# Performance work log

Measured on AMD Instinct MI355X. Metric: run time of the kernel, lower is better.

## Reference

```python
import math
import jax
import jax.numpy as jnp
from jax import lax

D_MODEL = 1024
BATCH = 8
SEQ = 2048
DEPTH = 2

GRID_W = 64
CTX_LEN = 256
N_MIXERS = 2
N_MLA_LAYERS = (DEPTH + N_MIXERS - 1) // N_MIXERS
N_S5_LAYERS = DEPTH // N_MIXERS
EPS = 1e-6

MLA_HEADS = 16
QK_NOPE_DIM = 64
QK_ROPE_DIM = 32
V_HEAD_DIM = 64
Q_LORA_RANK = 256
KV_LORA_RANK = 128
MLA_WIDTH = MLA_HEADS * V_HEAD_DIM
QK_DIM = QK_NOPE_DIM + QK_ROPE_DIM
SOFTMAX_SCALE = QK_DIM ** -0.5
ROPE_THETA = 10000.0
Q_BLOCK = 128
MLA_IN_WIDTH = Q_LORA_RANK + KV_LORA_RANK + QK_ROPE_DIM + MLA_WIDTH

S5_WIDTH = D_MODEL
S5_GROUP = 16
S5_GROUPS = S5_WIDTH // S5_GROUP
S5_STATE = 64
DT_MIN = 0.001
DT_MAX = 0.1


def rmsnorm(x, g):
    xf = x.astype(jnp.float32)
    y = xf * lax.rsqrt(jnp.mean(xf * xf, axis=-1, keepdims=True) + EPS)
    return (y * g.astype(jnp.float32)).astype(x.dtype)


def grid_positions(L):
    rows = L // GRID_W
    row = jnp.repeat(jnp.arange(rows, dtype=jnp.int32), GRID_W)
    col = jnp.tile(jnp.arange(GRID_W, dtype=jnp.int32), rows)
    return row, col


def rope_1d(x, pos):
    d = x.shape[-1]
    inv = 1.0 / (ROPE_THETA ** (jnp.arange(0, d, 2, dtype=jnp.float32) / d))
    ang = pos.astype(jnp.float32)[:, None] * inv[None, :]
    cos = jnp.cos(ang)[:, None, :].astype(x.dtype)
    sin = jnp.sin(ang)[:, None, :].astype(x.dtype)
    x1, x2 = x[..., : d // 2], x[..., d // 2:]
    return jnp.concatenate([x1 * cos - x2 * sin, x1 * sin + x2 * cos], axis=-1)


def axial_rope(x, row, col):
    h = x.shape[-1] // 2
    return jnp.concatenate([rope_1d(x[..., :h], row), rope_1d(x[..., h:], col)], axis=-1)


def mla_project(h, w_in, q_norm, w_uq, kv_norm, w_ukv):
    B_, L, _ = h.shape
    p = h @ w_in
    o1 = Q_LORA_RANK
    o2 = o1 + KV_LORA_RANK
    o3 = o2 + QK_ROPE_DIM
    cq, ckv, kr, z = p[..., :o1], p[..., o1:o2], p[..., o2:o3], p[..., o3:]
    q = (rmsnorm(cq, q_norm) @ w_uq).reshape(B_, L, MLA_HEADS, QK_DIM)
    kv = (rmsnorm(ckv, kv_norm) @ w_ukv).reshape(B_, L, MLA_HEADS, QK_NOPE_DIM + V_HEAD_DIM)
    q_nope, q_rope = q[..., :QK_NOPE_DIM], q[..., QK_NOPE_DIM:]
    k_nope, v = kv[..., :QK_NOPE_DIM], kv[..., QK_NOPE_DIM:]
    return q_nope, q_rope, k_nope, kr[:, :, None, :], v, z


def mla_keys(k_nope, kr):
    kr_b = jnp.broadcast_to(kr, k_nope.shape[:-1] + (QK_ROPE_DIM,))
    return jnp.concatenate([k_nope, kr_b], axis=-1)


def attend(q, k, v):
    s = jnp.einsum('bqhd,bkhd->bhqk', q.astype(jnp.float32), k.astype(jnp.float32)) * SOFTMAX_SCALE
    p = jax.nn.softmax(s, axis=-1)
    return jnp.einsum('bhqk,bkhd->bqhd', p, v.astype(jnp.float32)).astype(v.dtype)


def mla_mixer(h_lat, h_ctx, need_ctx, w_in, q_norm, w_uq, kv_norm, w_ukv, w_out):
    B_, L, _ = h_lat.shape
    Lc = h_ctx.shape[1]
    row, col = grid_positions(L)
    qn_l, qr_l, kn_l, kr_l, v_l, z_l = mla_project(h_lat, w_in, q_norm, w_uq, kv_norm, w_ukv)
    qn_c, qr_c, kn_c, kr_c, v_c, z_c = mla_project(h_ctx, w_in, q_norm, w_uq, kv_norm, w_ukv)
    q_lat = jnp.concatenate([qn_l, axial_rope(qr_l, row, col)], axis=-1)
    k_lat = mla_keys(kn_l, axial_rope(kr_l, row, col))
    k_ctx = mla_keys(kn_c, kr_c)
    k_all = jnp.concatenate([k_ctx, k_lat], axis=1)
    v_all = jnp.concatenate([v_c, v_l], axis=1)
    nb = L // Q_BLOCK
    qb = jnp.transpose(q_lat.reshape(B_, nb, Q_BLOCK, MLA_HEADS, QK_DIM), (1, 0, 2, 3, 4))
    ob = lax.map(lambda qq: attend(qq, k_all, v_all), qb)
    o_lat = jnp.transpose(ob, (1, 0, 2, 3, 4)).reshape(B_, L, MLA_WIDTH)
    out_lat = (o_lat * jax.nn.silu(z_l)) @ w_out
    out_ctx = None
    if need_ctx:
        q_ctx = jnp.concatenate([qn_c, qr_c], axis=-1)
        o_ctx = attend(q_ctx, k_ctx, v_c).reshape(B_, Lc, MLA_WIDTH)
        out_ctx = (o_ctx * jax.nn.silu(z_c)) @ w_out
    return out_lat, out_ctx


def s5_discretise(a_re, a_im, log_step, b_re, b_im):
    dt = jnp.exp(log_step.astype(jnp.float32))[:, None]
    ar = a_re.astype(jnp.float32)
    ai = a_im.astype(jnp.float32)
    mag = jnp.exp(ar * dt)
    lb_re = mag * jnp.cos(ai * dt)
    lb_im = mag * jnp.sin(ai * dt)
    den = ar * ar + ai * ai
    nr = lb_re - 1.0
    f_re = ((nr * ar + lb_im * ai) / den)[..., None]
    f_im = ((lb_im * ar - nr * ai) / den)[..., None]
    br = b_re.astype(jnp.float32)
    bi = b_im.astype(jnp.float32)
    bb_re = f_re * br - f_im * bi
    bb_im = f_re * bi + f_im * br
    return lb_re, lb_im, bb_re, bb_im


def linear_recurrence_combine(e1, e2):
    a1r, a1i, b1r, b1i = e1
    a2r, a2i, b2r, b2i = e2
    return (a2r * a1r - a2i * a1i,
            a2r * a1i + a2i * a1r,
            a2r * b1r - a2i * b1i + b2r,
            a2r * b1i + a2i * b1r + b2i)


def s5_scan(u, disc, c_re, c_im, s0, reverse):
    lb_re, lb_im, bb_re, bb_im = disc
    L = u.shape[1]
    bu_re = jnp.einsum('blgc,gpc->blgp', u, bb_re)
    bu_im = jnp.einsum('blgc,gpc->blgp', u, bb_im)
    if s0 is not None:
        s0r, s0i = s0
        idx = L - 1 if reverse else 0
        bu_re = bu_re.at[:, idx].add(lb_re * s0r - lb_im * s0i)
        bu_im = bu_im.at[:, idx].add(lb_re * s0i + lb_im * s0r)
    a_re = jnp.broadcast_to(lb_re, (1, L) + lb_re.shape)
    a_im = jnp.broadcast_to(lb_im, (1, L) + lb_im.shape)
    _, _, s_re, s_im = lax.associative_scan(
        linear_recurrence_combine, (a_re, a_im, bu_re, bu_im), reverse=reverse, axis=1)
    y = (jnp.einsum('blgp,gcp->blgc', s_re, c_re.astype(jnp.float32))
         - jnp.einsum('blgp,gcp->blgc', s_im, c_im.astype(jnp.float32)))
    fin = (s_re[:, 0], s_im[:, 0]) if reverse else (s_re[:, -1], s_im[:, -1])
    return y, fin


def s5_finish(y_ssm, u, z, d, w_glu, b_glu, w_out):
    B_, L, _ = u.shape
    y = y_ssm.reshape(B_, L, S5_WIDTH) + d.astype(jnp.float32) * u.astype(jnp.float32)
    y = jax.nn.gelu(y).astype(u.dtype)
    y = y * jax.nn.sigmoid(y @ w_glu + b_glu)
    return (y * jax.nn.silu(z)) @ w_out


def s5_mixer(h_lat, h_ctx, need_ctx, w_in, a_re, a_im, log_step, b_re, b_im, c_re, c_im,
             d, w_glu, b_glu, w_out):
    B_, L, _ = h_lat.shape
    Lc = h_ctx.shape[1]
    p_l = h_lat @ w_in
    p_c = h_ctx @ w_in
    u_l, z_l = p_l[..., :S5_WIDTH], p_l[..., S5_WIDTH:]
    u_c, z_c = p_c[..., :S5_WIDTH], p_c[..., S5_WIDTH:]
    g_l = u_l.astype(jnp.float32).reshape(B_, L, S5_GROUPS, S5_GROUP)
    g_c = u_c.astype(jnp.float32).reshape(B_, Lc, S5_GROUPS, S5_GROUP)
    y_l = jnp.zeros_like(g_l)
    y_c = jnp.zeros_like(g_c)
    for k, rev in enumerate((False, True)):
        disc = s5_discretise(a_re[k], a_im[k], log_step[k], b_re[k], b_im[k])
        yc_k, s_fin = s5_scan(g_c, disc, c_re[k], c_im[k], None, rev)
        yl_k, _ = s5_scan(g_l, disc, c_re[k], c_im[k], s_fin, rev)
        y_l = y_l + yl_k
        y_c = y_c + yc_k
    out_lat = s5_finish(y_l, u_l, z_l, d, w_glu, b_glu, w_out)
    out_ctx = s5_finish(y_c, u_c, z_c, d, w_glu, b_glu, w_out) if need_ctx else None
    return out_lat, out_ctx


def setup_inputs(seed: int = 0) -> dict:
    key = jax.random.key(seed)
    ks = jax.random.split(key, 32)

    def nrm(k, shape, scale):
        return jax.random.normal(k, shape, jnp.float32) * scale

    D, E = D_MODEL, MLA_WIDTH
    G, P, CH = S5_GROUPS, S5_STATE, S5_GROUP
    a_im_base = jnp.pi * jnp.arange(P, dtype=jnp.float32)
    return {
        'x': nrm(ks[0], (BATCH, SEQ, D), 1.0),
        'c': nrm(ks[1], (BATCH, D), 1.0),
        'ctx': nrm(ks[2], (BATCH, CTX_LEN, D), 1.0),
        'c_ctx': nrm(ks[3], (D,), 1.0),
        'ada_w': nrm(ks[4], (DEPTH, D, 3 * D), 0.5 * D ** -0.5),
        'ada_b': nrm(ks[5], (DEPTH, 3 * D), 0.01),
        'norm_g': 1.0 + nrm(ks[6], (DEPTH, D), 0.01),
        'mla_w_in': nrm(ks[7], (N_MLA_LAYERS, D, MLA_IN_WIDTH), D ** -0.5),
        'mla_q_norm': 1.0 + nrm(ks[8], (N_MLA_LAYERS, Q_LORA_RANK), 0.01),
        'mla_w_uq': nrm(ks[9], (N_MLA_LAYERS, Q_LORA_RANK, MLA_HEADS * QK_DIM), Q_LORA_RANK ** -0.5),
        'mla_kv_norm': 1.0 + nrm(ks[10], (N_MLA_LAYERS, KV_LORA_RANK), 0.01),
        'mla_w_ukv': nrm(ks[11], (N_MLA_LAYERS, KV_LORA_RANK, MLA_HEADS * (QK_NOPE_DIM + V_HEAD_DIM)),
                         KV_LORA_RANK ** -0.5),
        'mla_w_out': nrm(ks[12], (N_MLA_LAYERS, E, D), E ** -0.5),
        's5_w_in': nrm(ks[13], (N_S5_LAYERS, D, 2 * S5_WIDTH), D ** -0.5),
        's5_a_re': -0.5 + nrm(ks[14], (N_S5_LAYERS, 2, G, P), 0.01),
        's5_a_im': a_im_base + nrm(ks[15], (N_S5_LAYERS, 2, G, P), 0.01),
        's5_log_step': jax.random.uniform(ks[16], (N_S5_LAYERS, 2, G), jnp.float32,
                                          math.log(DT_MIN), math.log(DT_MAX)),
        's5_b_re': nrm(ks[17], (N_S5_LAYERS, 2, G, P, CH), (2 * CH) ** -0.5),
        's5_b_im': nrm(ks[18], (N_S5_LAYERS, 2, G, P, CH), (2 * CH) ** -0.5),
        's5_c_re': nrm(ks[19], (N_S5_LAYERS, 2, G, CH, P), P ** -0.5),
        's5_c_im': nrm(ks[20], (N_S5_LAYERS, 2, G, CH, P), P ** -0.5),
        's5_d': nrm(ks[21], (N_S5_LAYERS, S5_WIDTH), 1.0),
        's5_w_glu': nrm(ks[22], (N_S5_LAYERS, S5_WIDTH, S5_WIDTH), S5_WIDTH ** -0.5),
# ... rest of the reference not shown
```

## Files before the change

kernel.hip:

```cpp
#include <hip/hip_runtime.h>
#include <hip/hip_cooperative_groups.h>
#include <cstdio>
namespace cg = cooperative_groups;
#ifndef DUP
#define DUP 0
#endif
#ifndef USE_NAIVE
#define USE_NAIVE 0
#endif
#ifndef SINGLE_LAUNCH
#define SINGLE_LAUNCH 1
#endif

#define DI __device__ __forceinline__
typedef unsigned short bfr;

constexpr int D = 1024, NB = 8, SEQ = 2048, LC = 256, LALL = 2304;
constexpr int TOK = NB * LALL;
constexpr int NLAT = NB * SEQ;
constexpr int NH = 16, DQK = 96, DV = 64;
constexpr int NIN0 = 1440, NIN1 = 2048;
constexpr float EPS = 1e-6f;
constexpr float QSCALE = 0.10206207261596577f * 1.4426950408889634f;
constexpr int TC = 32;
constexpr int NCH = LALL / TC;
constexpr int NCHL = SEQ / TC;

enum { I_X = 0, I_C, I_CTX, I_CCTX, I_ADAW, I_ADAB, I_NORMG, I_WIN0, I_QNORM, I_WUQ, I_KVNORM, I_WUKV, I_WOUT0,
       I_WIN1, I_ARE, I_AIM, I_LOGSTEP, I_BRE, I_BIM, I_CRE, I_CIM, I_S5D, I_WGLU, I_BGLU, I_WOUT1, I_FINALG, N_INPUTS };

constexpr size_t al256(size_t x) { return (x + 255) & ~(size_t)255; }
constexpr size_t O_WT_IN0 = 0;
constexpr size_t O_WT_UQ = O_WT_IN0 + al256((size_t)NIN0 * 1024 * 2);
constexpr size_t O_WT_UKV = O_WT_UQ + al256((size_t)1536 * 256 * 2);
constexpr size_t O_WT_OUT0 = O_WT_UKV + al256((size_t)2048 * 128 * 2);
constexpr size_t O_WT_IN1 = O_WT_OUT0 + al256((size_t)1024 * 1024 * 2);
constexpr size_t O_WT_GLU = O_WT_IN1 + al256((size_t)2048 * 1024 * 2);
constexpr size_t O_WT_OUT1 = O_WT_GLU + al256((size_t)1024 * 1024 * 2);
constexpr size_t O_MOD = O_WT_OUT1 + al256((size_t)1024 * 1024 * 2);
constexpr size_t O_RS0 = O_MOD + al256((size_t)2 * 9 * 3072 * 4);
constexpr size_t O_PART1 = O_RS0 + al256((size_t)TOK * 4);
constexpr size_t O_PART2 = O_PART1 + al256((size_t)16 * TOK * 4);
constexpr size_t O_X1CTX = O_PART2 + al256((size_t)16 * NLAT * 4);
constexpr size_t O_KTAB = O_X1CTX + al256((size_t)NB * LC * 1024 * 4);
constexpr size_t O_WST = O_KTAB + al256((size_t)64 * 63 * 256 * 2);
constexpr size_t O_VOP = O_WST + al256((size_t)64 * 256 * 512 * 2);
constexpr size_t O_BAR = O_VOP + al256((size_t)64 * 512 * 256 * 2);
constexpr size_t BAR_BYTES = 3456 * 4;
constexpr size_t O_LAYER = O_BAR + al256(BAR_BYTES);
constexpr size_t O_PC = O_LAYER;
constexpr size_t O_SZ0 = O_PC + al256((size_t)TOK * 384 * 2);
constexpr size_t O_K = O_SZ0 + al256((size_t)TOK * 1024 * 2);
constexpr size_t O_VT = O_K + al256((size_t)NB * NH * LALL * DQK * 2);
constexpr size_t O_OG = O_VT + al256((size_t)NB * NH * DV * LALL * 2);
constexpr size_t O_END0 = O_OG + al256((size_t)TOK * 1024 * 2);
constexpr size_t O_U2 = O_LAYER;
constexpr size_t O_SZ1 = O_U2 + al256((size_t)64 * TOK * 16 * 2);
constexpr size_t O_SLOC = O_SZ1 + al256((size_t)NLAT * 1024 * 2);
constexpr size_t O_SIN = O_SLOC + al256((size_t)64 * (NB * NCH) * 256 * 4);
constexpr size_t O_YG = O_SIN + al256((size_t)64 * (NB * NCHL) * 256 * 2);
constexpr size_t O_END1 = O_YG + al256((size_t)NLAT * 1024 * 2);
constexpr size_t O_Y2 = O_SLOC;
constexpr size_t WS_NEED = (O_END0 > O_END1 ? O_END0 : O_END1);
static_assert(WS_NEED <= (size_t)256 * 1024 * 1024, "workspace too large");
static_assert((size_t)NB * NH * LALL * DQK * 2 <= (size_t)NLAT * 1024 * 4, "Q does not fit d_out");

struct Params {
  const float* in[N_INPUTS];
  float* out;
  char* ws;
  int prog[32];
  int nprog;
  int pad;
};

DI bfr f2bf(float x) {
  unsigned u = __float_as_uint(x);
  u += 0x7fffu + ((u >> 16) & 1u);
  return (bfr)(u >> 16);
}
DI int opaque_tid() {
  int t = threadIdx.x;
  asm volatile("" : "+v"(t));
  return t;
}
DI float bf2f(bfr b) { return __uint_as_float(((unsigned)b) << 16); }
DI float silu_f(float v) { return v / (1.f + __expf(-v)); }
DI float sigmoid_f(float v) { return 1.f / (1.f + __expf(-v)); }
DI float gelu_tanh(float v) {
  float u = 0.7978845608028654f * (v + 0.044715f * v * v * v);
  return 0.5f * v * (1.f + tanhf(u));
}
DI float wave_sum(float v) {
#pragma unroll
  for (int o = 32; o > 0; o >>= 1) v += __shfl_xor(v, o);
  return v;
}
DI float wave_max(float v) {
#pragma unroll
  for (int o = 32; o > 0; o >>= 1) v = fmaxf(v, __shfl_xor(v, o));
  return v;
}
DI const float* xrow0(const Params& p, int tok) {
  int b = tok / LALL, pos = tok - b * LALL;
  return pos < LC ? p.in[I_CTX] + ((size_t)(b * LC + pos)) * D : p.in[I_X] + ((size_t)(b * SEQ + pos - LC)) * D;
}
DI float* xrow1(const Params& p, int tok) {
  int b = tok / LALL, pos = tok - b * LALL;
  return pos < LC ? (float*)(p.ws + O_X1CTX) + ((size_t)(b * LC + pos)) * D : p.out + ((size_t)(b * SEQ + pos - LC)) * D;
}
DI const float* modrow(const Params& p, int layer, int tok) {
  int b = tok / LALL, pos = tok - b * LALL;
  int r = pos < LC ? 8 : b;
  return (const float*)(p.ws + O_MOD) + ((size_t)(layer * 9 + r)) * 3072;
}
DI void rope_cs(int fi, int posv, float& cs, float& sn) {
  float inv = __builtin_amdgcn_exp2f(-(float)fi * (13.287712379549449f / 8.f));
  float rev = (float)posv * inv * 0.15915494309189535f;
  rev -= floorf(rev);
  sn = __builtin_amdgcn_sinf(rev);
  cs = __builtin_amdgcn_cosf(rev);
}
DI float rope_apply(int j, float v, float vp, int lpos) {
  int posv = (j & 16) ? (lpos & 63) : (lpos >> 6);
  float cs, sn;
  rope_cs(j & 7, posv, cs, sn);
  return (j & 8) ? (vp * sn + v * cs) : (v * cs - vp * sn);
}

DI void s5_disc(const Params& p, int dir, int g, int pp, double& dt, double& ar, double& ai, float& fr, float& fi) {
  dt = exp((double)p.in[I_LOGSTEP][dir * 64 + g]);
  ar = (double)p.in[I_ARE][(dir * 64 + g) * 64 + pp];
  ai = (double)p.in[I_AIM][(dir * 64 + g) * 64 + pp];
  double mag = exp(ar * dt);
  double a = ai * dt;
  a -= 6.283185307179586 * rint(a * 0.15915494309189535);
  float sn, cs;
  sincosf((float)a, &sn, &cs);
  double lr = mag * (double)cs, li = mag * (double)sn;
  double den = ar * ar + ai * ai, nr = lr - 1.0;
  fr = (float)((nr * ar + li * ai) / den);
  fi = (float)((li * ar - nr * ai) / den);
}
DI void s5_pow(double dt, double ar, double ai, int k, float& wr, float& wi) {
  double mag = exp(ar * dt * (double)k);
  double a = ai * dt * (double)k;
  a -= 6.283185307179586 * rint(a * 0.15915494309189535);
  float sn, cs;
  sincosf((float)a, &sn, &cs);
  wr = (float)mag * cs;
  wi = (float)mag * sn;
}

enum { PH_PREP = 0, PH_N1, PH_N2, PH_N3, PH_N4, PH_N4B, PH_N5, PH_N6A, PH_N6B, PH_N9, PH_N10, PH_N10B, PH_FINAL,
       PH_O1, PH_O2, PH_O3, PH_O4, PH_O5, PH_O6, PH_O7, PH_O8, PH_O9, PH_O10, PH_COUNT };

constexpr int SMEM_BYTES = 48 * 1024;


DI void prep_transpose(const Params& p, int widx, int tile, char* smem) {
  const int tidx_ = opaque_tid();
  int K, N;
  size_t dst;
  const float* W;
  const float* scl = nullptr;
  switch (widx) {
    case 0: W = p.in[I_WIN0]; K = 1024; N = NIN0; dst = O_WT_IN0; break;
    case 1: W = p.in[I_WUQ]; K = 256; N = 1536; dst = O_WT_UQ; scl = p.in[I_QNORM]; break;
    case 2: W = p.in[I_WUKV]; K = 128; N = 2048; dst = O_WT_UKV; scl = p.in[I_KVNORM]; break;
    case 3: W = p.in[I_WOUT0]; K = 1024; N = 1024; dst = O_WT_OUT0; break;
    case 4: W = p.in[I_WIN1]; K = 1024; N = NIN1; dst = O_WT_IN1; break;
    case 5: W = p.in[I_WGLU]; K = 1024; N = 1024; dst = O_WT_GLU; break;
    default: W = p.in[I_WOUT1]; K = 1024; N = 1024; dst = O_WT_OUT1; break;
  }
  float (*t)[33] = (float (*)[33])smem;
  int ntn = N / 32;
  int kt = tile / ntn, nt = tile - kt * ntn;
  int tx = tidx_ & 31, ty = tidx_ >> 5;
#pragma unroll
  for (int i = 0; i < 4; ++i) {
    int k = kt * 32 + ty + 8 * i, n = nt * 32 + tx;
    float v = W[(size_t)k * N + n];
    if (scl) v *= scl[k];
    t[ty + 8 * i][tx] = v;
  }
  __syncthreads();
  bfr* Wt = (bfr*)(p.ws + dst);
#pragma unroll
  for (int i = 0; i < 4; ++i) {
    int n = nt * 32 + ty + 8 * i, k = kt * 32 + tx;
    Wt[(size_t)n * K + k] = f2bf(t[tx][ty + 8 * i]);
  }
  __syncthreads();
}

DI void prep_mod(const Params& p, int unit, char* smem) {
  const int tidx_ = opaque_tid();
  int layer = unit / 192, cgp = unit - layer * 192;
  float* sil = (float*)smem;
  float* red = sil + 9 * 1024;
  for (int i = tidx_; i < 9 * 1024; i += 256) {
    int r = i >> 10, k = i & 1023;
    float v = r < 8 ? p.in[I_C][r * 1024 + k] : p.in[I_CCTX][k];
    sil[i] = silu_f(v);
  }
  __syncthreads();
  int nn = tidx_ & 15, kg = tidx_ >> 4;
  int n = cgp * 16 + nn;
  const float* W = p.in[I_ADAW] + (size_t)layer * 1024 * 3072 + n;
  float acc[9];
#pragma unroll
  for (int r = 0; r < 9; ++r) acc[r] = 0.f;
#pragma unroll 8
  for (int k = kg * 64; k < kg * 64 + 64; ++k) {
    float w = W[(size_t)k * 3072];
#pragma unroll
    for (int r = 0; r < 9; ++r) acc[r] += sil[r * 1024 + k] * w;
  }
#pragma unroll
  for (int r = 0; r < 9; ++r) red[(kg * 9 + r) * 16 + nn] = acc[r];
  __syncthreads();
  if (tidx_ < 144) {
    int r = tidx_ >> 4, c = tidx_ & 15;
    int nc = cgp * 16 + c;
    float s = p.in[I_ADAB][layer * 3072 + nc];
#pragma unroll
    for (int g = 0; g < 16; ++g) s += red[(g * 9 + r) * 16 + c];
    ((float*)(p.ws + O_MOD))[((size_t)(layer * 9 + r)) * 3072 + nc] = s;
  }
  __syncthreads();
}

DI void prep_rs0(const Params& p, int unit) {
  const int tidx_ = opaque_tid();
  int tok = unit * 4 + (tidx_ >> 6);
  int lane = tidx_ & 63;
  const float4* r = (const float4*)xrow0(p, tok);
  float s = 0.f;
#pragma unroll
  for (int i = 0; i < 4; ++i) {
    float4 v = r[lane + 64 * i];
    s += v.x * v.x + v.y * v.y + v.z * v.z + v.w * v.w;
  }
  s = wave_sum(s);
  if (lane == 0) ((float*)(p.ws + O_RS0))[tok] = rsqrtf(s * (1.f / 1024.f) + EPS);
}

DI void prep_ktab(const Params& p, int unit, char* smem) {
  const int tidx_ = opaque_tid();
  int g = unit / 63, lagidx = unit - g * 63;
  int lag = lagidx - 31;
  float2* E = (float2*)smem;
  int tid = tidx_;
  if (tid < 128) {
    int dir = tid >> 6, pp = tid & 63;
    bool used = (dir == 0) ? (lag >= 0) : (lag <= 0);
    float2 e = make_float2(0.f, 0.f);
    if (used) {
      double dt, ar, ai;
      float fr, fi, wr, wi;
      s5_disc(p, dir, g, pp, dt, ar, ai, fr, fi);
      s5_pow(dt, ar, ai, lag < 0 ? -lag : lag, wr, wi);
      e.x = wr * fr - wi * fi;
      e.y = wr * fi + wi * fr;
    }
    E[tid] = e;
  }
  __syncthreads();
  int c = tid >> 4, c2 = tid & 15;
  float acc = 0.f;
  for (int dir = 0; dir < 2; ++dir) {
    bool used = (dir == 0) ? (lag >= 0) : (lag <= 0);
    if (!used) continue;
    const float* bre = p.in[I_BRE] + ((size_t)(dir * 64 + g)) * 64 * 16;
    const float* bim = p.in[I_BIM] + ((size_t)(dir * 64 + g)) * 64 * 16;
    const float* cre = p.in[I_CRE] + ((size_t)(dir * 64 + g)) * 16 * 64;
    const float* cim = p.in[I_CIM] + ((size_t)(dir * 64 + g)) * 16 * 64;
#pragma unroll 8
    for (int pp = 0; pp < 64; ++pp) {
      float2 e = E[dir * 64 + pp];
      float br = bre[pp * 16 + c2], bi = bim[pp * 16 + c2];
      float gr = e.x * br - e.y * bi, gi = e.x * bi + e.y * br;
      float cr = cre[c * 64 + pp], ci = cim[c * 64 + pp];
      acc += cr * gr - ci * gi;
    }
  }
  ((bfr*)(p.ws + O_KTAB))[((size_t)unit * 16 + c) * 16 + c2] = f2bf(acc);
  __syncthreads();
}

DI void prep_ops(const Params& p, int unit) {
  const int tidx_ = opaque_tid();
  int idx = unit * 256 + tidx_;
  int pp = idx & 63, t = (idx >> 6) & 31, dir = (idx >> 11) & 1, g = idx >> 12;
  double dt, ar, ai;
  float fr, fi, wr, wi;
  s5_disc(p, dir, g, pp, dt, ar, ai, fr, fi);
  s5_pow(dt, ar, ai, dir == 0 ? (TC - 1 - t) : t, wr, wi);
  float er = wr * fr - wi * fi, ei = wr * fi + wi * fr;
  const float* bre = p.in[I_BRE] + (((size_t)(dir * 64 + g)) * 64 + pp) * 16;
  const float* bim = p.in[I_BIM] + (((size_t)(dir * 64 + g)) * 64 + pp) * 16;
  bfr* wst = (bfr*)(p.ws + O_WST) + (size_t)g * 256 * 512;
  bfr* rre = wst + (size_t)(dir * 128 + pp) * 512 + t * 16;
  bfr* rim = wst + (size_t)(dir * 128 + 64 + pp) * 512 + t * 16;
#pragma unroll
  for (int c2 = 0; c2 < 16; ++c2) {
    float br = bre[c2], bi = bim[c2];
    rre[c2] = f2bf(er * br - ei * bi);
    rim[c2] = f2bf(er * bi + ei * br);
  }
  s5_pow(dt, ar, ai, dir == 0 ? (t + 1) : (TC - t), wr, wi);
  const float* cre = p.in[I_CRE] + ((size_t)(dir * 64 + g)) * 16 * 64;
  const float* cim = p.in[I_CIM] + ((size_t)(dir * 64 + g)) * 16 * 64;
  bfr* vop = (bfr*)(p.ws + O_VOP) + (size_t)g * 512 * 256;
#pragma unroll
  for (int c = 0; c < 16; ++c) {
    float cr = cre[c * 64 + pp], ci = cim[c * 64 + pp];
    float dr = cr * wr - ci * wi, di = cr * wi + ci * wr;
    vop[(size_t)(t * 16 + c) * 256 + dir * 128 + pp] = f2bf(dr);
    vop[(size_t)(t * 16 + c) * 256 + dir * 128 + 64 + pp] = f2bf(-di);
  }
}

constexpr int TR_T0 = 32 * 45, TR_T1 = 8 * 48, TR_T2 = 4 * 64, TR_T3 = 1024, TR_T4 = 32 * 64, TR_T5 = 1024, TR_T6 = 1024;
constexpr int TR_TOTAL = TR_T0 + TR_T1 + TR_T2 + TR_T3 + TR_T4 + TR_T5 + TR_T6;
constexpr int U_MOD = 384, U_RS0 = TOK / 4, U_KTAB = 64 * 63, U_OPS = 64 * 2 * 64 * 32 / 256;
constexpr int PREP_UNITS = TR_TOTAL + U_MOD + U_RS0 + U_KTAB + U_OPS;

DI void phase_prep(const Params& p, char* smem) {
  for (int u = blockIdx.x; u < PREP_UNITS; u += gridDim.x) {
    int v = u;
    if (v < U_MOD) { prep_mod(p, v, smem); continue; }
    v -= U_MOD;
    if (v < TR_TOTAL) {
      int w = 0;
      if (v >= TR_T0) { v -= TR_T0; w = 1;
        if (v >= TR_T1) { v -= TR_T1; w = 2;
          if (v >= TR_T2) { v -= TR_T2; w = 3;
            if (v >= TR_T3) { v -= TR_T3; w = 4;
              if (v >= TR_T4) { v -= TR_T4; w = 5;
                if (v >= TR_T5) { v -= TR_T5; w = 6; } } } } } }
      prep_transpose(p, w, v, smem);
      continue;
    }
    v -= TR_TOTAL;
    if (v < U_RS0) { prep_rs0(p, v); continue; }
    v -= U_RS0;
    if (v < U_KTAB) { prep_ktab(p, v, smem); continue; }
    v -= U_KTAB;
    prep_ops(p, v);
  }
}

DI void phase_n1(const Params& p) {
  const float* W = p.in[I_WIN0];
  const float* rs0 = (const float*)(p.ws + O_RS0);
  const float* ng = p.in[I_NORMG];
  const size_t total = (size_t)TOK * NIN0;
  for (size_t idx = (size_t)blockIdx.x * 256 + threadIdx.x; idx < total; idx += (size_t)gridDim.x * 256) {
    int tok = (int)(idx / NIN0), n = (int)(idx - (size_t)tok * NIN0);
    int b = tok / LALL, pos = tok - b * LALL;
    bool lat = pos >= LC;
    const float* xr = xrow0(p, tok);
    const float* md = modrow(p, 0, tok);
    float rs = rs0[tok];
    bool rope = lat && n >= 384 && n < 416;
    int n2 = rope ? (n ^ 8) : n;
    float acc = 0.f, acc2 = 0.f;
    for (int k = 0; k < 1024; ++k) {
      float h = xr[k] * rs * ng[k] * (1.f + md[1024 + k]) + md[k];
      acc += h * W[(size_t)k * NIN0 + n];
      acc2 += h * W[(size_t)k * NIN0 + n2];
    }
    if (n < 384) {
      ((bfr*)(p.ws + O_PC))[(size_t)tok * 384 + n] = f2bf(acc);
    } else if (n < 416) {
      int j = n - 384;
      float v = rope ? rope_apply(j, acc, acc2, pos - LC) : acc;
      bfr bv = f2bf(v);
// ... 232 lines not shown
}

DI void phase_n9(const Params& p) {
  const float* W = p.in[I_WGLU];
  const bfr* YG = (const bfr*)(p.ws + O_YG);
  const bfr* SZ1 = (const bfr*)(p.ws + O_SZ1);
  bfr* Y2 = (bfr*)(p.ws + O_Y2);
  const size_t total = (size_t)NLAT * 1024;
  for (size_t idx = (size_t)blockIdx.x * 256 + threadIdx.x; idx < total; idx += (size_t)gridDim.x * 256) {
    int lt = (int)(idx >> 10), n = (int)(idx & 1023);
    float acc = p.in[I_BGLU][n];
    for (int k = 0; k < 1024; ++k) acc += bf2f(YG[(size_t)lt * 1024 + k]) * W[(size_t)k * 1024 + n];
    float y = bf2f(YG[idx]);
    Y2[idx] = f2bf(y * sigmoid_f(acc) * bf2f(SZ1[idx]));
  }
}

DI void phase_n10(const Params& p) {
  const float* W = p.in[I_WOUT1];
  const bfr* Y2 = (const bfr*)(p.ws + O_Y2);
  const float* mod = (const float*)(p.ws + O_MOD);
  const size_t total = (size_t)NLAT * 1024;
  for (size_t idx = (size_t)blockIdx.x * 256 + threadIdx.x; idx < total; idx += (size_t)gridDim.x * 256) {
    int lt = (int)(idx >> 10), n = (int)(idx & 1023);
    int b = lt >> 11;
    float acc = 0.f;
    for (int k = 0; k < 1024; ++k) acc += bf2f(Y2[(size_t)lt * 1024 + k]) * W[(size_t)k * 1024 + n];
    p.out[idx] = p.out[idx] + mod[((size_t)(9 + b)) * 3072 + 2048 + n] * acc;
  }
}

DI void phase_final(const Params& p) {
  const int tidx_ = opaque_tid();
  const float* part = (const float*)(p.ws + O_PART2);
  const float* fg = p.in[I_FINALG];
  int lane = tidx_ & 63;
  for (int r = blockIdx.x * 4 + (tidx_ >> 6); r < NLAT; r += gridDim.x * 4) {
    float rs = rs_from_part(part, NLAT, r);
    float4* row = (float4*)(p.out + (size_t)r * D);
    const float4* g4 = (const float4*)fg;
#pragma unroll
    for (int i = 0; i < 4; ++i) {
      float4 v = row[lane + 64 * i];
      float4 g = g4[lane + 64 * i];
      v.x *= rs * g.x; v.y *= rs * g.y; v.z *= rs * g.z; v.w *= rs * g.w;
      row[lane + 64 * i] = v;
    }
  }
}

typedef short bf16x8 __attribute__((ext_vector_type(8)));
typedef short s16x4 __attribute__((ext_vector_type(4)));
typedef float f32x16 __attribute__((ext_vector_type(16)));
typedef __bf16 bf2_t __attribute__((ext_vector_type(2)));
typedef float f2_t __attribute__((ext_vector_type(2)));
DI unsigned pk2(float a, float b) {
  f2_t v = {a, b};
  bf2_t r = __builtin_convertvector(v, bf2_t);
  return __builtin_bit_cast(unsigned, r);
}
#define SCHED_FENCE() __builtin_amdgcn_sched_barrier(0)
#define MFMA32(a, b, c) __builtin_amdgcn_mfma_f32_32x32x16_bf16((a), (b), (c), 0, 0, 0)
DI int xcd_swz(int u, int per) {
  int x = u & 7, q = u >> 3;
  int qq = q / per;
  return (x + 8 * qq) * per + (q - qq * per);
}
DI int crow(int i, int h) { return (i & 3) + 8 * (i >> 2) + 4 * h; }

constexpr int LDT = 72;
struct GemmSmem {
  bfr A[128 * LDT];
  bfr B[128 * LDT];
  float gs[1024];
  float sh[1024];
  float rs[128];
};
static_assert(sizeof(GemmSmem) <= SMEM_BYTES, "smem");

DI void zero_acc(f32x16 (&acc)[2][2]) {
#pragma unroll
  for (int a = 0; a < 2; ++a)
#pragma unroll
    for (int b = 0; b < 2; ++b)
#pragma unroll
      for (int i = 0; i < 16; ++i) acc[a][b][i] = 0.f;
}

template <bool AF32, class AAddr, class BAddr>
DI void gemm_main(f32x16 (&acc)[2][2], int KT, AAddr aaddr, BAddr baddr, GemmSmem* sm) {
  const int tid = opaque_tid(), lane = tid & 63, wave = tid >> 6;
  const int wm = wave >> 1, wn = wave & 1, r = lane & 31, h = lane >> 5;
  uint4 bv0, bv1, bv2, bv3, av0, av1, av2, av3;
  float4 af0, af1, af2, af3, af4, af5, af6, af7;
  const int lrow = tid >> 3, lkc = (tid & 7) * 8;
  const int frow = tid >> 4, fkc = (tid & 15) * 4;
#define GM_LOAD(KT_)                                                                     \
  {                                                                                      \
    const int kk_ = (KT_) * 64;                                                          \
    bv0 = *(const uint4*)baddr(lrow, kk_ + lkc);                                         \
    bv1 = *(const uint4*)baddr(lrow + 32, kk_ + lkc);                                    \
    bv2 = *(const uint4*)baddr(lrow + 64, kk_ + lkc);                                    \
    bv3 = *(const uint4*)baddr(lrow + 96, kk_ + lkc);                                    \
    if constexpr (AF32) {                                                                \
      af0 = *(const float4*)(aaddr(frow) + kk_ + fkc);                                   \
      af1 = *(const float4*)(aaddr(frow + 16) + kk_ + fkc);                              \
      af2 = *(const float4*)(aaddr(frow + 32) + kk_ + fkc);                              \
      af3 = *(const float4*)(aaddr(frow + 48) + kk_ + fkc);                              \
      af4 = *(const float4*)(aaddr(frow + 64) + kk_ + fkc);                              \
      af5 = *(const float4*)(aaddr(frow + 80) + kk_ + fkc);                              \
      af6 = *(const float4*)(aaddr(frow + 96) + kk_ + fkc);                              \
      af7 = *(const float4*)(aaddr(frow + 112) + kk_ + fkc);                             \
    } else {                                                                             \
// ... 93 lines not shown
      __syncthreads();
    }
  }
}

DI float transpose_reduce16(float (&v)[16], int lane) {
  float r8[8], r4[4], r2[2];
  {
    bool up = lane & 8;
#pragma unroll
    for (int i = 0; i < 8; ++i) {
      float send = up ? v[i] : v[i + 8];
      float keep = up ? v[i + 8] : v[i];
      r8[i] = keep + __shfl_xor(send, 8);
    }
  }
  {
    bool up = lane & 4;
#pragma unroll
    for (int i = 0; i < 4; ++i) {
      float send = up ? r8[i] : r8[i + 4];
      float keep = up ? r8[i + 4] : r8[i];
      r4[i] = keep + __shfl_xor(send, 4);
    }
  }
  {
    bool up = lane & 2;
#pragma unroll
    for (int i = 0; i < 2; ++i) {
      float send = up ? r4[i] : r4[i + 2];
      float keep = up ? r4[i + 2] : r4[i];
      r2[i] = keep + __shfl_xor(send, 2);
    }
  }
  bool up = lane & 1;
  float send = up ? r2[0] : r2[1];
  float keep = up ? r2[1] : r2[0];
  return keep + __shfl_xor(send, 1);
}

#define WAVE_IDS                                              \
  const int tid = opaque_tid(), lane = tid & 63, wave = tid >> 6; \
  const int wm = wave >> 1, wn = wave & 1, r = lane & 31, h = lane >> 5; \
  (void)wm; (void)wn; (void)r; (void)h;

DI void phase_o1(const Params& p, char* smem) {
  GemmSmem* sm = (GemmSmem*)smem;
  WAVE_IDS
  const int NT = 12, units = (TOK / 128) * NT;
  const bfr* WT = (const bfr*)(p.ws + O_WT_IN0);
  const float* RS0 = (const float*)(p.ws + O_RS0);
  bfr* PC = (bfr*)(p.ws + O_PC);
  bfr* SZ0 = (bfr*)(p.ws + O_SZ0);
  bfr* Kb = (bfr*)(p.ws + O_K);
  for (int u = blockIdx.x; u < units; u += gridDim.x) {
    const int us = xcd_swz(u, NT);
    int mt = us / NT, nt = us - mt * NT;
    int m0 = mt * 128, n0 = nt * 128;
    __syncthreads();
    const float* md = modrow(p, 0, m0);
    const float* ng = p.in[I_NORMG];
    for (int k = tid; k < 1024; k += 256) {
      sm->gs[k] = ng[k] * (1.f + md[1024 + k]);
      sm->sh[k] = md[k];
    }
    if (tid < 128) sm->rs[tid] = RS0[m0 + tid];
    __syncthreads();
    const float* abase = xrow0(p, m0);
    f32x16 acc[2][2];
    zero_acc(acc);
    gemm_main<true>(
        acc, 16, [&](int row) { return abase + (size_t)row * 1024; },
        [&](int row, int k) {
          int n = n0 + row;
          n = n < NIN0 ? n : NIN0 - 1;
          return WT + (size_t)n * 1024 + k;
        },
        sm);
    int b = m0 / LALL, pos0 = m0 - b * LALL;
    bool lat = pos0 >= LC;
#pragma unroll
    for (int mi = 0; mi < 2; ++mi)
#pragma unroll
      for (int ni = 0; ni < 2; ++ni) {
        int col0 = n0 + wn * 64 + ni * 32;
        if (col0 >= NIN0) continue;
        int col = col0 + r;
#pragma unroll
        for (int i = 0; i < 16; ++i) {
          int row = wm * 64 + mi * 32 + crow(i, h);
          int tok = m0 + row;
          float v = acc[mi][ni][i];
          if (col0 < 384) {
            PC[(size_t)tok * 384 + col] = f2bf(v);
          } else if (col0 == 384) {
            float vp = __shfl_xor(v, 8);
            int pos = pos0 + row;
            float val = lat ? rope_apply(r, v, vp, pos - LC) : v;
            bfr bv = f2bf(val);
            for (int hh = 0; hh < NH; ++hh) Kb[(((size_t)(b * NH + hh)) * LALL + pos) * DQK + 64 + r] = bv;
          } else {
            SZ0[(size_t)tok * 1024 + (col - 416)] = f2bf(silu_f(v));
          }
          SCHED_FENCE();
        }
      }
  }
}

DI void phase_o2(const Params& p, char* smem) {
  GemmSmem* sm = (GemmSmem*)smem;
  WAVE_IDS
  const int UQ = (TOK / 128) * 12, UKV = (TOK / 128) * 16;
  const bfr* PC = (const bfr*)(p.ws + O_PC);
  bfr* Q = (bfr*)p.out;
  bfr* Kb = (bfr*)(p.ws + O_K);
  bfr* VT = (bfr*)(p.ws + O_VT);
  for (int u = blockIdx.x; u < UQ + UKV; u += gridDim.x) {
    const int us = xcd_swz(u, 28);
    int mt = us / 28, rem = us - mt * 28;
    bool isq = rem < 12;
    int nt = isq ? rem : rem - 12;
    int m0 = mt * 128, n0 = nt * 128;
    int Kd = isq ? 256 : 128;
    int aoff = isq ? 0 : 256;
    const bfr* WT = (const bfr*)(p.ws + (isq ? O_WT_UQ : O_WT_UKV));
    __syncthreads();
    {
      int row = tid >> 1, half = tid & 1;
      const bfr* ap = PC + (size_t)(m0 + row) * 384 + aoff + half * (Kd / 2);
      float ss = 0.f;
      for (int j = 0; j < Kd / 16; ++j) {
        uint4 v = *(const uint4*)(ap + j * 8);
        unsigned w[4] = {v.x, v.y, v.z, v.w};
#pragma unroll
        for (int e = 0; e < 4; ++e) {
          float lo = __uint_as_float(w[e] << 16), hi = __uint_as_float(w[e] & 0xffff0000u);
          ss += lo * lo + hi * hi;
        }
      }
      ss += __shfl_xor(ss, 1);
      if (half == 0) sm->rs[row] = rsqrtf(ss / (float)Kd + EPS);
    }
    __syncthreads();
    f32x16 acc[2][2];
    zero_acc(acc);
    gemm_main<false>(
        acc, Kd / 64, [&](int row, int k) { return PC + (size_t)(m0 + row) * 384 + aoff + k; },
        [&](int row, int k) { return WT + (size_t)(n0 + row) * Kd + k; }, sm);
    int b = m0 / LALL, pos0 = m0 - b * LALL;
    bool lat = pos0 >= LC;
#pragma unroll
    for (int mi = 0; mi < 2; ++mi)
#pragma unroll
      for (int ni = 0; ni < 2; ++ni) {
        int col0 = n0 + wn * 64 + ni * 32;
        if (isq) {
          int hh = col0 / 96, d0 = col0 - hh * 96;
          bool rope = lat && d0 == 64;
#pragma unroll
          for (int i = 0; i < 16; ++i) {
            int row = wm * 64 + mi * 32 + crow(i, h);
            int pos = pos0 + row;
            float v = acc[mi][ni][i] * sm->rs[row];
            float vp = __shfl_xor(v, 8);
            float val = rope ? rope_apply(r, v, vp, pos - LC) : v;
            Q[(((size_t)(b * NH + hh)) * LALL + pos) * DQK + d0 + r] = f2bf(val * QSCALE);
            SCHED_FENCE();
          }
        } else {
          int hh = col0 >> 7, d0 = col0 & 127;
          if (d0 < 64) {
#pragma unroll
            for (int i = 0; i < 16; ++i) {
              int row = wm * 64 + mi * 32 + crow(i, h);
              int pos = pos0 + row;
              float v = acc[mi][ni][i] * sm->rs[row];
              Kb[(((size_t)(b * NH + hh)) * LALL + pos) * DQK + d0 + r] = f2bf(v);
              SCHED_FENCE();
            }
          } else {
            int dvv = d0 - 64 + r;
#pragma unroll
            for (int g4 = 0; g4 < 4; ++g4) {
              int row = wm * 64 + mi * 32 + 8 * g4 + 4 * h;
              int pos = pos0 + row;
              uint2 o;
              o.x = pk2(acc[mi][ni][4 * g4 + 0] * sm->rs[row + 0], acc[mi][ni][4 * g4 + 1] * sm->rs[row + 1]);
              o.y = pk2(acc[mi][ni][4 * g4 + 2] * sm->rs[row + 2], acc[mi][ni][4 * g4 + 3] * sm->rs[row + 3]);
              *(uint2*)(VT + (((size_t)(b * NH + hh)) * DV + dvv) * LALL + pos) = o;
            }
          }
        }
      }
  }
}

constexpr int KLD = 104;
constexpr int VLD = 68;
struct AttnSmem {
  bfr K[64 * KLD];
  bfr V[64 * VLD];
};
static_assert(sizeof(AttnSmem) <= SMEM_BYTES, "smem");

DI void attn_item(const Params& p, AttnSmem* sm, int bh, int qpos0, int nkeys) {
  WAVE_IDS
  const bfr* Q = (const bfr*)p.out;
  const bfr* Kg = (const bfr*)(p.ws + O_K) + (size_t)bh * LALL * DQK;
  const bfr* Vg = (const bfr*)(p.ws + O_VT) + (size_t)bh * DV * LALL;
  const int qpos = qpos0 + wave * 32 + r;
  bf16x8 bq[6];
  {
    const bfr* qp = Q + ((size_t)bh * LALL + qpos) * DQK + 8 * h;
#pragma unroll
    for (int s = 0; s < 6; ++s) bq[s] = *(const bf16x8*)(qp + 16 * s);
  }
  f32x16 o[2];
#pragma unroll
  for (int d = 0; d < 2; ++d)
#pragma unroll
    for (int i = 0; i < 16; ++i) o[d][i] = 0.f;
  float mrun = 0.f, lrun = 0.f;
  uint4 kv0, kv1, kv2, vv0, vv1;
  const int kr0 = tid / 12, kc0 = (tid - kr0 * 12) * 8;
  const int kr1 = (tid + 256) / 12, kc1 = (tid + 256 - kr1 * 12) * 8;
  const int kr2 = (tid + 512) / 12, kc2 = (tid + 512 - kr2 * 12) * 8;
  const int vr0 = tid >> 3, vc0 = (tid & 7) * 8;
#define AT_GLOAD(KEY0_)                                                          \
  {                                                                              \
    const int key0_ = (KEY0_);                                                   \
    kv0 = *(const uint4*)(Kg + (size_t)(key0_ + kr0) * DQK + kc0);               \
    kv1 = *(const uint4*)(Kg + (size_t)(key0_ + kr1) * DQK + kc1);               \
    kv2 = *(const uint4*)(Kg + (size_t)(key0_ + kr2) * DQK + kc2);               \
    vv0 = *(const uint4*)(Vg + (size_t)vr0 * LALL + key0_ + vc0);                \
    vv1 = *(const uint4*)(Vg + (size_t)(vr0 + 32) * LALL + key0_ + vc0);         \
  }
#define AT_LSTORE()                                                              \
  {                                                                              \
    *(uint4*)(sm->K + kr0 * KLD + kc0) = kv0;                                    \
    *(uint4*)(sm->K + kr1 * KLD + kc1) = kv1;                                    \
    *(uint4*)(sm->K + kr2 * KLD + kc2) = kv2;                                    \
    uint2* d0_ = (uint2*)(sm->V + vr0 * VLD + vc0);                              \
    d0_[0] = make_uint2(vv0.x, vv0.y);                                           \
    d0_[1] = make_uint2(vv0.z, vv0.w);                                           \
    uint2* d1_ = (uint2*)(sm->V + (vr0 + 32) * VLD + vc0);                       \
    d1_[0] = make_uint2(vv1.x, vv1.y);                                           \
    d1_[1] = make_uint2(vv1.z, vv1.w);                                           \
  }
  const int NTI = nkeys / 64;
  AT_GLOAD(0)
  for (int it = 0; it < NTI; ++it) {
    AT_LSTORE()
    __syncthreads();
    if (it + 1 < NTI) AT_GLOAD((it + 1) * 64)
    SCHED_FENCE();
    f32x16 st[2];
    const float ninit = -mrun;
#pragma unroll
    for (int kb = 0; kb < 2; ++kb) {
#pragma unroll
      for (int i = 0; i < 16; ++i) st[kb][i] = ninit;
#pragma unroll
      for (int s = 0; s < 6; ++s) {
        bf16x8 ka = *(const bf16x8*)(sm->K + (kb * 32 + r) * KLD + 16 * s + 8 * h);
        st[kb] = MFMA32(ka, bq[s], st[kb]);
      }
    }
    float mx = fmaxf(fmaxf(st[0][0], st[0][1]), st[1][0]);
#pragma unroll
    for (int i = 2; i < 16; i += 2) mx = fmaxf(fmaxf(mx, st[0][i]), st[0][i + 1]);
#pragma unroll
    for (int i = 1; i < 15; i += 2) mx = fmaxf(fmaxf(mx, st[1][i]), st[1][i + 1]);
    mx = fmaxf(mx, st[1][15]);
    mx = fmaxf(mx, __shfl_xor(mx, 32));
    const bool need = (it == 0) || (mx > 8.f);
    if (__any(need)) {
      const float delta = need ? mx : 0.f;
      const float alpha = __builtin_amdgcn_exp2f(-delta);
      mrun += delta;
      lrun *= alpha;
#pragma unroll
      for (int d = 0; d < 2; ++d)
#pragma unroll
        for (int i = 0; i < 16; ++i) o[d][i] *= alpha;
#pragma unroll
      for (int kb = 0; kb < 2; ++kb)
#pragma unroll
        for (int i = 0; i < 16; ++i) st[kb][i] -= delta;
    }
    float ps = 0.f;
#pragma unroll
    for (int kb = 0; kb < 2; ++kb)
#pragma unroll
      for (int i = 0; i < 16; ++i) {
        float e = __builtin_amdgcn_exp2f(st[kb][i]);
        st[kb][i] = e;
        ps += e;
      }
    lrun += ps;
#pragma unroll
    for (int kb = 0; kb < 2; ++kb)
#pragma unroll
      for (int s2 = 0; s2 < 2; ++s2) {
        unsigned pw[4];
#pragma unroll
        for (int j = 0; j < 4; ++j) pw[j] = pk2(st[kb][8 * s2 + 2 * j], st[kb][8 * s2 + 2 * j + 1]);
        bf16x8 pb;
        {
          uint4 t = make_uint4(pw[0], pw[1], pw[2], pw[3]);
          pb = __builtin_bit_cast(bf16x8, t);
        }
#pragma unroll
        for (int d = 0; d < 2; ++d) {
          const bfr* vp = sm->V + (d * 32 + r) * VLD + kb * 32 + 16 * s2 + 4 * h;
          uint2 lo = *(const uint2*)vp;
          uint2 hi = *(const uint2*)(vp + 8);
// ... 611 lines not shown
```

Measured before the change: 1.239 ms.

## Share rope key across heads, batch ktab lags, widen transpose tiles, interleave QK MFMAs

The decoupled rotary key is now stored once per token in a separate buffer instead of being replicated into all 16 heads' K rows, and the attention loader reads the nope and rope parts from their two buffers. The K buffer shrinks to 64 columns per head, which cuts redundant global writes and reads. Alongside this, the weight-transpose prep handles 128-row tiles and writes packed 16-byte bf16 stores, and the S5 kernel-table prep computes 9 lags per unit so the B·C products are reused across lags. The QK MFMA loop is also reordered so the two key blocks interleave. Costs are extra pointer selection in the loader, more registers in prep, and fewer prep work units.

```diff
diff --git a/kernel.hip b/kernel.hip
--- a/kernel.hip
+++ b/kernel.hip
@@ -51,9 +51,10 @@
 constexpr size_t O_PC = O_LAYER;
 constexpr size_t O_SZ0 = O_PC + al256((size_t)TOK * 384 * 2);
 constexpr size_t O_K = O_SZ0 + al256((size_t)TOK * 1024 * 2);
-constexpr size_t O_VT = O_K + al256((size_t)NB * NH * LALL * DQK * 2);
+constexpr size_t O_VT = O_K + al256((size_t)NB * NH * LALL * 64 * 2);
 constexpr size_t O_OG = O_VT + al256((size_t)NB * NH * DV * LALL * 2);
-constexpr size_t O_END0 = O_OG + al256((size_t)TOK * 1024 * 2);
+constexpr size_t O_KR = O_OG + al256((size_t)TOK * 1024 * 2);
+constexpr size_t O_END0 = O_KR + al256((size_t)TOK * 32 * 2);
 constexpr size_t O_U2 = O_LAYER;
 constexpr size_t O_SZ1 = O_U2 + al256((size_t)64 * TOK * 16 * 2);
 constexpr size_t O_SLOC = O_SZ1 + al256((size_t)NLAT * 1024 * 2);
@@ -78,6 +79,13 @@
   unsigned u = __float_as_uint(x);
   u += 0x7fffu + ((u >> 16) & 1u);
   return (bfr)(u >> 16);
+}
+typedef __bf16 bf2_t __attribute__((ext_vector_type(2)));
+typedef float f2_t __attribute__((ext_vector_type(2)));
+DI unsigned pk2(float a, float b) {
+  f2_t v = {a, b};
+  bf2_t r = __builtin_convertvector(v, bf2_t);
+  return __builtin_bit_cast(unsigned, r);
 }
 DI int opaque_tid() {
   int t = threadIdx.x;
@@ -177,19 +185,28 @@
   int ntn = N / 32;
   int kt = tile / ntn, nt = tile - kt * ntn;
   int tx = tidx_ & 31, ty = tidx_ >> 5;
-#pragma unroll
-  for (int i = 0; i < 4; ++i) {
-    int k = kt * 32 + ty + 8 * i, n = nt * 32 + tx;
-    float v = W[(size_t)k * N + n];
-    if (scl) v *= scl[k];
-    t[ty + 8 * i][tx] = v;
-  }
+  float v[16];
+#pragma unroll
+  for (int i = 0; i < 16; ++i) {
+    int k = kt * 128 + ty + 8 * i, n = nt * 32 + tx;
+    v[i] = W[(size_t)k * N + n];
+  }
+  if (scl) {
+#pragma unroll
+    for (int i = 0; i < 16; ++i) v[i] *= scl[kt * 128 + ty + 8 * i];
+  }
+#pragma unroll
+  for (int i = 0; i < 16; ++i) t[ty + 8 * i][tx] = v[i];
   __syncthreads();
   bfr* Wt = (bfr*)(p.ws + dst);
-#pragma unroll
-  for (int i = 0; i < 4; ++i) {
-    int n = nt * 32 + ty + 8 * i, k = kt * 32 + tx;
-    Wt[(size_t)n * K + k] = f2bf(t[tx][ty + 8 * i]);
+  {
+    int nl = tidx_ >> 3, kc = (tidx_ & 7) * 16;
+    unsigned w[8];
+#pragma unroll
+    for (int j = 0; j < 8; ++j) w[j] = pk2(t[kc + 2 * j][nl], t[kc + 2 * j + 1][nl]);
+    uint4* dstp = (uint4*)(Wt + (size_t)(nt * 32 + nl) * K + kt * 128 + kc);
+    dstp[0] = make_uint4(w[0], w[1], w[2], w[3]);
+    dstp[1] = make_uint4(w[4], w[5], w[6], w[7]);
   }
   __syncthreads();
 }
@@ -248,12 +265,12 @@
 
 DI void prep_ktab(const Params& p, int unit, char* smem) {
   const int tidx_ = opaque_tid();
-  int g = unit / 63, lagidx = unit - g * 63;
-  int lag = lagidx - 31;
+  int g = unit / 7, lg = unit - g * 7;
   float2* E = (float2*)smem;
   int tid = tidx_;
-  if (tid < 128) {
-    int dir = tid >> 6, pp = tid & 63;
+  for (int i = tid; i < 9 * 128; i += 256) {
+    int l = i >> 7, dir = (i >> 6) & 1, pp = i & 63;
+    int lag = lg * 9 + l - 31;
     bool used = (dir == 0) ? (lag >= 0) : (lag <= 0);
     float2 e = make_float2(0.f, 0.f);
     if (used) {
@@ -264,28 +281,33 @@
       e.x = wr * fr - wi * fi;
       e.y = wr * fi + wi * fr;
     }
-    E[tid] = e;
+    E[i] = e;
   }
   __syncthreads();
   int c = tid >> 4, c2 = tid & 15;
-  float acc = 0.f;
+  float acc[9];
+#pragma unroll
+  for (int l = 0; l < 9; ++l) acc[l] = 0.f;
   for (int dir = 0; dir < 2; ++dir) {
-    bool used = (dir == 0) ? (lag >= 0) : (lag <= 0);
-    if (!used) continue;
     const float* bre = p.in[I_BRE] + ((size_t)(dir * 64 + g)) * 64 * 16;
     const float* bim = p.in[I_BIM] + ((size_t)(dir * 64 + g)) * 64 * 16;
     const float* cre = p.in[I_CRE] + ((size_t)(dir * 64 + g)) * 16 * 64;
     const float* cim = p.in[I_CIM] + ((size_t)(dir * 64 + g)) * 16 * 64;
-#pragma unroll 8
+#pragma unroll 4
     for (int pp = 0; pp < 64; ++pp) {
-      float2 e = E[dir * 64 + pp];
       float br = bre[pp * 16 + c2], bi = bim[pp * 16 + c2];
-      float gr = e.x * br - e.y * bi, gi = e.x * bi + e.y * br;
       float cr = cre[c * 64 + pp], ci = cim[c * 64 + pp];
-      acc += cr * gr - ci * gi;
-    }
-  }
-  ((bfr*)(p.ws + O_KTAB))[((size_t)unit * 16 + c) * 16 + c2] = f2bf(acc);
+      float mr = cr * br - ci * bi, mi = cr * bi + ci * br;
+#pragma unroll
+      for (int l = 0; l < 9; ++l) {
+        float2 e = E[(l * 2 + dir) * 64 + pp];
+        acc[l] += mr * e.x - mi * e.y;
+      }
+    }
+  }
+  bfr* KT = (bfr*)(p.ws + O_KTAB);
+#pragma unroll
+  for (int l = 0; l < 9; ++l) KT[(((size_t)g * 63 + lg * 9 + l) * 16 + c) * 16 + c2] = f2bf(acc[l]);
   __syncthreads();
 }
 
@@ -322,9 +344,9 @@
   }
 }
 
-constexpr int TR_T0 = 32 * 45, TR_T1 = 8 * 48, TR_T2 = 4 * 64, TR_T3 = 1024, TR_T4 = 32 * 64, TR_T5 = 1024, TR_T6 = 1024;
+constexpr int TR_T0 = 8 * 45, TR_T1 = 2 * 48, TR_T2 = 1 * 64, TR_T3 = 256, TR_T4 = 8 * 64, TR_T5 = 256, TR_T6 = 256;
 constexpr int TR_TOTAL = TR_T0 + TR_T1 + TR_T2 + TR_T3 + TR_T4 + TR_T5 + TR_T6;
-constexpr int U_MOD = 384, U_RS0 = TOK / 4, U_KTAB = 64 * 63, U_OPS = 64 * 2 * 64 * 32 / 256;
+constexpr int U_MOD = 384, U_RS0 = TOK / 4, U_KTAB = 64 * 7, U_OPS = 64 * 2 * 64 * 32 / 256;
 constexpr int PREP_UNITS = TR_TOTAL + U_MOD + U_RS0 + U_KTAB + U_OPS;
 
 DI void phase_prep(const Params& p, char* smem) {
@@ -663,13 +685,6 @@
 typedef short bf16x8 __attribute__((ext_vector_type(8)));
 typedef short s16x4 __attribute__((ext_vector_type(4)));
 typedef float f32x16 __attribute__((ext_vector_type(16)));
-typedef __bf16 bf2_t __attribute__((ext_vector_type(2)));
-typedef float f2_t __attribute__((ext_vector_type(2)));
-DI unsigned pk2(float a, float b) {
-  f2_t v = {a, b};
-  bf2_t r = __builtin_convertvector(v, bf2_t);
-  return __builtin_bit_cast(unsigned, r);
-}
 #define SCHED_FENCE() __builtin_amdgcn_sched_barrier(0)
 #define MFMA32(a, b, c) __builtin_amdgcn_mfma_f32_32x32x16_bf16((a), (b), (c), 0, 0, 0)
 DI int xcd_swz(int u, int per) {
@@ -869,7 +884,7 @@
   const float* RS0 = (const float*)(p.ws + O_RS0);
   bfr* PC = (bfr*)(p.ws + O_PC);
   bfr* SZ0 = (bfr*)(p.ws + O_SZ0);
-  bfr* Kb = (bfr*)(p.ws + O_K);
+  bfr* KRb = (bfr*)(p.ws + O_KR);
   for (int u = blockIdx.x; u < units; u += gridDim.x) {
     const int us = xcd_swz(u, NT);
     int mt = us / NT, nt = us - mt * NT;
@@ -914,8 +929,7 @@
             float vp = __shfl_xor(v, 8);
             int pos = pos0 + row;
             float val = lat ? rope_apply(r, v, vp, pos - LC) : v;
-            bfr bv = f2bf(val);
-            for (int hh = 0; hh < NH; ++hh) Kb[(((size_t)(b * NH + hh)) * LALL + pos) * DQK + 64 + r] = bv;
+            KRb[(size_t)tok * 32 + r] = f2bf(val);
           } else {
             SZ0[(size_t)tok * 1024 + (col - 416)] = f2bf(silu_f(v));
           }
@@ -993,7 +1007,7 @@
               int row = wm * 64 + mi * 32 + crow(i, h);
               int pos = pos0 + row;
               float v = acc[mi][ni][i] * sm->rs[row];
-              Kb[(((size_t)(b * NH + hh)) * LALL + pos) * DQK + d0 + r] = f2bf(v);
+              Kb[(((size_t)(b * NH + hh)) * LALL + pos) * 64 + d0 + r] = f2bf(v);
               SCHED_FENCE();
             }
           } else {
@@ -1024,7 +1038,8 @@
 DI void attn_item(const Params& p, AttnSmem* sm, int bh, int qpos0, int nkeys) {
   WAVE_IDS
   const bfr* Q = (const bfr*)p.out;
-  const bfr* Kg = (const bfr*)(p.ws + O_K) + (size_t)bh * LALL * DQK;
+  const bfr* Kg = (const bfr*)(p.ws + O_K) + (size_t)bh * LALL * 64;
+  const bfr* KRg = (const bfr*)(p.ws + O_KR) + (size_t)(bh / NH) * LALL * 32;
   const bfr* Vg = (const bfr*)(p.ws + O_VT) + (size_t)bh * DV * LALL;
   const int qpos = qpos0 + wave * 32 + r;
   bf16x8 bq[6];
@@ -1044,12 +1059,16 @@
   const int kr1 = (tid + 256) / 12, kc1 = (tid + 256 - kr1 * 12) * 8;
   const int kr2 = (tid + 512) / 12, kc2 = (tid + 512 - kr2 * 12) * 8;
   const int vr0 = tid >> 3, vc0 = (tid & 7) * 8;
+  const bfr* kp0 = kc0 < 64 ? Kg + (size_t)kr0 * 64 + kc0 : KRg + (size_t)kr0 * 32 + (kc0 - 64);
+  const bfr* kp1 = kc1 < 64 ? Kg + (size_t)kr1 * 64 + kc1 : KRg + (size_t)kr1 * 32 + (kc1 - 64);
+  const bfr* kp2 = kc2 < 64 ? Kg + (size_t)kr2 * 64 + kc2 : KRg + (size_t)kr2 * 32 + (kc2 - 64);
+  const int ks0 = kc0 < 64 ? 64 : 32, ks1 = kc1 < 64 ? 64 : 32, ks2 = kc2 < 64 ? 64 : 32;
 #define AT_GLOAD(KEY0_)                                                          \
   {                                                                              \
     const int key0_ = (KEY0_);                                                   \
-    kv0 = *(const uint4*)(Kg + (size_t)(key0_ + kr0) * DQK + kc0);               \
-    kv1 = *(const uint4*)(Kg + (size_t)(key0_ + kr1) * DQK + kc1);               \
-    kv2 = *(const uint4*)(Kg + (size_t)(key0_ + kr2) * DQK + kc2);               \
+    kv0 = *(const uint4*)(kp0 + (size_t)key0_ * ks0);                            \
+    kv1 = *(const uint4*)(kp1 + (size_t)key0_ * ks1);                            \
+    kv2 = *(const uint4*)(kp2 + (size_t)key0_ * ks2);                            \
     vv0 = *(const uint4*)(Vg + (size_t)vr0 * LALL + key0_ + vc0);                \
     vv1 = *(const uint4*)(Vg + (size_t)(vr0 + 32) * LALL + key0_ + vc0);         \
   }
@@ -1075,11 +1094,13 @@
     f32x16 st[2];
     const float ninit = -mrun;
 #pragma unroll
-    for (int kb = 0; kb < 2; ++kb) {
+    for (int kb = 0; kb < 2; ++kb)
 #pragma unroll
       for (int i = 0; i < 16; ++i) st[kb][i] = ninit;
 #pragma unroll
-      for (int s = 0; s < 6; ++s) {
+    for (int s = 0; s < 6; ++s) {
+#pragma unroll
+      for (int kb = 0; kb < 2; ++kb) {
         bf16x8 ka = *(const bf16x8*)(sm->K + (kb * 32 + r) * KLD + 16 * s + 8 * h);
         st[kb] = MFMA32(ka, bq[s], st[kb]);
       }
```

Measured after the change: 1.163 ms. 1.07x faster.
